# Performance work log

Hardware: AMD Instinct MI355X
Metric: run time of the kernel (lower is better)

## Reference

```python
import math
import jax, jax.numpy as jnp
from jax import lax
import numpy as np

D_MODEL = 1024
BATCH = 1
SEQ = 16384
DEPTH = 1

EPS = 1e-6
SSM_WIDTH = 512
SSM_GROUP = 16
SSM_GROUPS = SSM_WIDTH // SSM_GROUP
SSM_STATE = 64
DT_MIN = 1e-3
DT_MAX = 1e-1
NSA_HEADS = 8
NSA_KV_HEADS = 2
GQA_RATIO = NSA_HEADS // NSA_KV_HEADS
HEAD_DIM = 64
NSA_WIDTH = NSA_HEADS * HEAD_DIM
KV_WIDTH = NSA_KV_HEADS * HEAD_DIM
CMP_LEN = 32
CMP_STRIDE = 16
CMP_HIDDEN = 256
SLC_LEN = 64
N_SEL = 16
N_LOCAL = 2
WINDOW = 512
Q_BLOCK = 128
BIG = 1e4
REL_BUCKETS = 32
REL_MAX_DIST = 128
D_FF = -(-8 * D_MODEL // (3 * 256)) * 256

IN_SIZES = [SSM_WIDTH, NSA_WIDTH] + [KV_WIDTH] * 6 + [3 * NSA_HEADS, 2 * D_MODEL]
IN_COLS = sum(IN_SIZES)
IN_SPLITS = [int(v) for v in np.cumsum(IN_SIZES)[:-1]]


def rmsnorm(x, g):
    x32 = x.astype(jnp.float32)
    y = x32 * lax.rsqrt(jnp.mean(x32 * x32, axis=-1, keepdims=True) + EPS)
    return (y * g.astype(jnp.float32)).astype(x.dtype)


def masked_softmax(logits, mask):
    l = jnp.where(mask, logits.astype(jnp.float32), -1e30)
    m = jnp.max(l, axis=-1, keepdims=True)
    p = jnp.exp(l - m) * mask
    return p / jnp.maximum(jnp.sum(p, axis=-1, keepdims=True), 1e-30)


def t5_bucket(dist):
    n = jnp.maximum(dist, 0)
    max_exact = REL_BUCKETS // 2
    nf = jnp.maximum(n, 1).astype(jnp.float32)
    large = max_exact + (jnp.log(nf / max_exact) / math.log(REL_MAX_DIST / max_exact)
                         * (REL_BUCKETS - max_exact)).astype(jnp.int32)
    large = jnp.minimum(large, REL_BUCKETS - 1)
    return jnp.where(n < max_exact, n, large)


def head_bias(rel_bias, dist):
    b = rel_bias.astype(jnp.float32)[t5_bucket(dist)]
    b = b.reshape(dist.shape + (NSA_KV_HEADS, GQA_RATIO))
    return jnp.transpose(b, (2, 3, 0, 1))


def s5_mixer(u, a_re, a_im, log_dt, b_re, b_im, c_re, c_im, d, w_glu):
    bsz, s, _ = u.shape
    f32 = jnp.float32
    lam = lax.complex(a_re.astype(f32), a_im.astype(f32))
    dt = jnp.exp(log_dt.astype(f32))[:, None]
    lam_bar = jnp.exp(lam * dt)
    b = lax.complex(b_re.astype(f32), b_im.astype(f32))
    b_bar = ((lam_bar - 1.0) / lam)[..., None] * b
    c = lax.complex(c_re.astype(f32), c_im.astype(f32))
    ug = u.astype(f32).reshape(bsz, s, SSM_GROUPS, SSM_GROUP)
    bu = jnp.einsum("bsgc,gpc->bsgp", ug.astype(jnp.complex64), b_bar)
    a = jnp.broadcast_to(lam_bar, bu.shape)

    def combine(e1, e2):
        a1, x1 = e1
        a2, x2 = e2
        return a1 * a2, a2 * x1 + x2

    _, states = lax.associative_scan(combine, (a, bu), axis=1)
    y = jnp.einsum("bsgp,gcp->bsgc", states, c).real \
        + d.astype(f32).reshape(SSM_GROUPS, SSM_GROUP) * ug
    y = y.reshape(bsz, s, SSM_WIDTH).astype(u.dtype)
    z = jax.nn.gelu(y)
    return z * jax.nn.sigmoid(z @ w_glu)


def compress(k, pos, w1, w2):
    bsz, s = k.shape[0], k.shape[1]
    n_cmp = (s - CMP_LEN) // CMP_STRIDE + 1
    idx = np.arange(n_cmp)[:, None] * CMP_STRIDE + np.arange(CMP_LEN)[None, :]
    blocks = k[:, idx] + pos[None, None, :, None, :]
    blocks = jnp.transpose(blocks, (0, 1, 3, 2, 4)).reshape(bsz, n_cmp, NSA_KV_HEADS, CMP_LEN * HEAD_DIM)
    return jax.nn.gelu(blocks @ w1) @ w2


def nsa_mixer(q, kc, vc, ks, vs, kw, vw, gates, rel_bias):
    bsz, s = q.shape[0], q.shape[1]
    n_cmp = kc.shape[1]
    n_slc = s // SLC_LEN
    n_sel = min(N_SEL, n_slc)
    n_qblk = s // Q_BLOCK
    cmp_end = jnp.asarray(np.arange(n_cmp) * CMP_STRIDE + CMP_LEN - 1, dtype=jnp.int32)
    ratio = SLC_LEN // CMP_STRIDE
    front = CMP_LEN // CMP_STRIDE - 1
    w_ov = [float(v) for v in np.convolve(np.ones(ratio), np.ones(CMP_LEN // CMP_STRIDE))]
    back = ratio * n_slc + len(w_ov) - 1 - front - n_cmp
    ks_t = jnp.transpose(ks.reshape(bsz, n_slc, SLC_LEN, NSA_KV_HEADS, HEAD_DIM), (0, 3, 1, 2, 4))
    vs_t = jnp.transpose(vs.reshape(bsz, n_slc, SLC_LEN, NSA_KV_HEADS, HEAD_DIM), (0, 3, 1, 2, 4))
    pad_w = ((0, 0), (WINDOW, 0), (0, 0), (0, 0))
    kw_pad = jnp.pad(kw, pad_w)
    vw_pad = jnp.pad(vw, pad_w)
    tab_t = rel_bias.astype(jnp.float32).T.reshape(NSA_KV_HEADS, GQA_RATIO, REL_BUCKETS)
    bi = jnp.arange(bsz).reshape(bsz, 1, 1, 1)
    gi = jnp.arange(NSA_KV_HEADS).reshape(1, NSA_KV_HEADS, 1, 1)
    gi6 = jnp.arange(NSA_KV_HEADS).reshape(1, NSA_KV_HEADS, 1, 1, 1, 1)
    ri6 = jnp.arange(GQA_RATIO).reshape(1, 1, GQA_RATIO, 1, 1, 1)
    blk = jnp.arange(n_slc)

    def block(i):
        s0 = i * Q_BLOCK
        t = s0 + jnp.arange(Q_BLOCK)
        qb = lax.dynamic_slice_in_dim(q, s0, Q_BLOCK, axis=1)
        gb = lax.dynamic_slice_in_dim(gates, s0, Q_BLOCK, axis=1)
        dist_c = t[:, None] - cmp_end[None, :]
        logit_c = jnp.einsum("bqgrd,bngd->bgrqn", qb, kc) + head_bias(rel_bias, dist_c)
        p_c = masked_softmax(logit_c, dist_c >= 0)
        o_c = jnp.einsum("bgrqn,bngd->bqgrd", p_c.astype(vc.dtype), vc)
        imp = jnp.pad(p_c.sum(axis=2), ((0, 0), (0, 0), (0, 0), (front, back)))
        p_slc = sum(w_ov[o] * imp[..., o:o + ratio * n_slc:ratio] for o in range(len(w_ov)))
        cur = t // SLC_LEN
        valid = blk[None, :] <= cur[:, None]
        forced = valid & ((blk[None, :] == 0) | (blk[None, :] >= cur[:, None] - (N_LOCAL - 1)))
        score = jnp.where(forced, BIG, jnp.where(valid, p_slc, -BIG))
        _, sel = lax.top_k(score, n_sel)
        ks_g = ks_t[bi, gi, sel]
        vs_g = vs_t[bi, gi, sel]
        pos_s = sel[..., None] * SLC_LEN + jnp.arange(SLC_LEN)
        dist_s = t[None, None, :, None, None] - pos_s
        bias_s = tab_t[gi6, ri6, t5_bucket(dist_s)[:, :, None]]
        logit_s = jnp.einsum("bqgrd,bgqksd->bgrqks", qb, ks_g) + bias_s
        kflat = n_sel * SLC_LEN
        p_s = masked_softmax(logit_s.reshape(bsz, NSA_KV_HEADS, GQA_RATIO, Q_BLOCK, kflat),
                             (dist_s >= 0).reshape(bsz, NSA_KV_HEADS, 1, Q_BLOCK, kflat))
        o_s = jnp.einsum("bgrqk,bgqkd->bqgrd", p_s.astype(vs.dtype),
                         vs_g.reshape(bsz, NSA_KV_HEADS, Q_BLOCK, kflat, HEAD_DIM))
        kwb = lax.dynamic_slice_in_dim(kw_pad, s0, WINDOW + Q_BLOCK, axis=1)
        vwb = lax.dynamic_slice_in_dim(vw_pad, s0, WINDOW + Q_BLOCK, axis=1)
        pos_w = s0 - WINDOW + jnp.arange(WINDOW + Q_BLOCK)
        dist_w = t[:, None] - pos_w[None, :]
        mask_w = (dist_w >= 0) & (dist_w < WINDOW) & (pos_w[None, :] >= 0)
        logit_w = jnp.einsum("bqgrd,bkgd->bgrqk", qb, kwb) + head_bias(rel_bias, dist_w)
        p_w = masked_softmax(logit_w, mask_w)
        o_w = jnp.einsum("bgrqk,bkgd->bqgrd", p_w.astype(vw.dtype), vwb)
        o = gb[..., 0:1] * o_c + gb[..., 1:2] * o_s + gb[..., 2:3] * o_w
        return o.reshape(bsz, Q_BLOCK, NSA_WIDTH)

    out = lax.map(block, jnp.arange(n_qblk))
    return jnp.transpose(out, (1, 0, 2, 3)).reshape(bsz, s, NSA_WIDTH)


def setup_inputs(seed: int = 0) -> dict:
    key = jax.random.key(seed)
    ks = jax.random.split(key, 32)
    nrm = lambda k, shape, scale: jax.random.normal(k, shape, jnp.float32) * scale
    L = DEPTH
    n_idx = jnp.arange(SSM_STATE, dtype=jnp.float32)
    return {
        "x": nrm(ks[0], (BATCH, SEQ, D_MODEL), 1.0),
        "norm_mix_g": 1.0 + nrm(ks[1], (L, D_MODEL), 0.01),
        "w_in": nrm(ks[2], (L, D_MODEL, IN_COLS), D_MODEL ** -0.5),
        "ssm_a_re": -0.5 + nrm(ks[3], (L, SSM_GROUPS, SSM_STATE), 0.01),
        "ssm_a_im": math.pi * n_idx + nrm(ks[4], (L, SSM_GROUPS, SSM_STATE), 0.01),
        "ssm_log_dt": jax.random.uniform(ks[5], (L, SSM_GROUPS), jnp.float32,
                                         math.log(DT_MIN), math.log(DT_MAX)),
        "ssm_b_re": nrm(ks[6], (L, SSM_GROUPS, SSM_STATE, SSM_GROUP), (2 * SSM_GROUP) ** -0.5),
        "ssm_b_im": nrm(ks[7], (L, SSM_GROUPS, SSM_STATE, SSM_GROUP), (2 * SSM_GROUP) ** -0.5),
        "ssm_c_re": nrm(ks[8], (L, SSM_GROUPS, SSM_GROUP, SSM_STATE), SSM_STATE ** -0.5),
        "ssm_c_im": nrm(ks[9], (L, SSM_GROUPS, SSM_GROUP, SSM_STATE), SSM_STATE ** -0.5),
        "ssm_d": nrm(ks[10], (L, SSM_WIDTH), 1.0),
        "ssm_w_glu": nrm(ks[11], (L, SSM_WIDTH, SSM_WIDTH), SSM_WIDTH ** -0.5),
        "w_up_ssm": nrm(ks[12], (L, SSM_WIDTH, D_MODEL), SSM_WIDTH ** -0.5),
        "cmp_pos_k": nrm(ks[13], (L, CMP_LEN, HEAD_DIM), 0.1),
        "cmp_pos_v": nrm(ks[14], (L, CMP_LEN, HEAD_DIM), 0.1),
        "cmp_w1_k": nrm(ks[15], (L, CMP_LEN * HEAD_DIM, CMP_HIDDEN), (CMP_LEN * HEAD_DIM) ** -0.5),
        "cmp_w2_k": nrm(ks[16], (L, CMP_HIDDEN, HEAD_DIM), CMP_HIDDEN ** -0.5),
        "cmp_w1_v": nrm(ks[17], (L, CMP_LEN * HEAD_DIM, CMP_HIDDEN), (CMP_LEN * HEAD_DIM) ** -0.5),
        "cmp_w2_v": nrm(ks[18], (L, CMP_HIDDEN, HEAD_DIM), CMP_HIDDEN ** -0.5),
        "rel_bias": nrm(ks[19], (REL_BUCKETS, NSA_HEADS), 0.5),
        "w_up_nsa": nrm(ks[20], (L, NSA_WIDTH, D_MODEL), NSA_WIDTH ** -0.5),
        "w_out": nrm(ks[21], (L, D_MODEL, D_MODEL), D_MODEL ** -0.5),
        "norm_ffn_g": 1.0 + nrm(ks[22], (L, D_MODEL), 0.01),
        "w_ffn_gate": nrm(ks[23], (L, D_MODEL, D_FF), D_MODEL ** -0.5),
        "w_ffn_up": nrm(ks[24], (L, D_MODEL, D_FF), D_MODEL ** -0.5),
        "w_ffn_down": nrm(ks[25], (L, D_FF, D_MODEL), D_FF ** -0.5),
        "norm_final_g": 1.0 + nrm(ks[26], (D_MODEL,), 0.01),
    }


def reference(x, norm_mix_g, w_in, ssm_a_re, ssm_a_im, ssm_log_dt, ssm_b_re, ssm_b_im,
              ssm_c_re, ssm_c_im, ssm_d, ssm_w_glu, w_up_ssm, cmp_pos_k, cmp_pos_v,
              cmp_w1_k, cmp_w2_k, cmp_w1_v, cmp_w2_v, rel_bias, w_up_nsa, w_out,
              norm_ffn_g, w_ffn_gate, w_ffn_up, w_ffn_down, norm_final_g):
    bsz, s, _ = x.shape
    kv_shape = (bsz, s, NSA_KV_HEADS, HEAD_DIM)
    for l in range(DEPTH):
        h = rmsnorm(x, norm_mix_g[l])
# ... rest of the reference not shown
```

## Files before the change

kernel.hip:

```cpp
#include <hip/hip_runtime.h>
#include <hip/hip_cooperative_groups.h>
#include <cstdio>
#include <cstdint>
namespace cg = cooperative_groups;

#ifndef MK_N_LAUNCHES
#define MK_N_LAUNCHES 1
#endif

namespace pg8 {
#define PG8_LAS __attribute__((address_space(3)))
typedef unsigned short bf16_t;
typedef short bf16x8 __attribute__((ext_vector_type(8)));
typedef float f32x4 __attribute__((ext_vector_type(4)));
typedef unsigned u32x4 __attribute__((ext_vector_type(4)));
constexpr int BM = 256, BK = 64, HALF = 128, HTB = HALF * BK * 2, STAGE_BYTES = 8 * HTB, NXCD = 8, WGM = 8;

__host__ __device__ __forceinline__ int lds_byte(int r, int c) { const int st = (r >> 4) * 2 + (c >> 5), rr = r & 15, cc = c & 31, ob = rr * 64 + cc * 2; return st * 1024 + (ob ^ (((ob >> 9) & 1) << 5)); }
__host__ __device__ __forceinline__ void stage_rc(int b, int& R, int& C) { const int st = b / 1024, sb = b % 1024, swz = sb ^ (((sb >> 9) & 1) << 5); R = (st >> 1) * 16 + swz / 64; C = (st & 1) * 32 + (swz % 64) / 2; }
__host__ __device__ __forceinline__ int perm32(int rho) { const int n = rho >> 4, i = rho & 15; return 8 * (i >> 2) + 4 * n + (i & 3); }

struct Unit { int pm, pn, ks, seg; };
struct Gemm { const bf16_t* A; const bf16_t* Bt; int M, N, K, ld; const bf16_t* A2; const bf16_t* Bt2; };

// ... 581 lines not shown
__device__ __forceinline__ float xmax16(float v) { auto r = __builtin_amdgcn_permlane16_swap(__float_as_uint(v), __float_as_uint(v), false, false); return fmaxf(__uint_as_float(r[0]), __uint_as_float(r[1])); }
__device__ __forceinline__ float xsum16(float v) { auto r = __builtin_amdgcn_permlane16_swap(__float_as_uint(v), __float_as_uint(v), false, false); return __uint_as_float(r[0]) + __uint_as_float(r[1]); }
__device__ __forceinline__ float max16(const f32x16& a) {
    const float m0 = fmaxf(fmaxf(a[0], a[1]), fmaxf(a[2], a[3])), m1 = fmaxf(fmaxf(a[4], a[5]), fmaxf(a[6], a[7])), m2 = fmaxf(fmaxf(a[8], a[9]), fmaxf(a[10], a[11])), m3 = fmaxf(fmaxf(a[12], a[13]), fmaxf(a[14], a[15]));
    return fmaxf(fmaxf(m0, m1), fmaxf(m2, m3)); }
__device__ __forceinline__ float sum16(const f32x16& a) {
    const float s0 = (a[0] + a[1]) + (a[2] + a[3]), s1 = (a[4] + a[5]) + (a[6] + a[7]), s2 = (a[8] + a[9]) + (a[10] + a[11]), s3 = (a[12] + a[13]) + (a[14] + a[15]);
    return (s0 + s1) + (s2 + s3); }
__device__ __forceinline__ int fenc(float f) { int k = __float_as_int(f); return k ^ ((k >> 31) & 0x7fffffff); }
__device__ __forceinline__ float fdec(int k) { return __int_as_float(k ^ ((k >> 31) & 0x7fffffff)); }
#define MFMA32(a, b, c) __builtin_amdgcn_mfma_f32_32x32x16_bf16((a), (b), (c), 0, 0, 0)
#define MFMA16(a, b, c) __builtin_amdgcn_mfma_f32_16x16x32_bf16((a), (b), (c), 0, 0, 0)
#define DPPI(x, ctrl) __builtin_amdgcn_update_dpp(0, (x), (ctrl), 0xF, 0xF, false)

struct AttnPtrs { const bf16* Q; const bf16* KCB; const bf16x8* VTC; const bf16* KW; const bf16x8* VTW; const bf16* KS; const bf16x8* VTS; const bf16* GN; bf16* O; };

__device__ __forceinline__ void attn_stageA(const AttnPtrs& P, int lane, int wave, int tile0, int g, LAS unsigned char* lds) {
    const int hi = lane >> 5, c32 = lane & 31, ti = c32 >> 2, hr = c32 & 3, h = g * 4 + hr, t0 = tile0 + 8 * wave, t = t0 + ti;
    LAS float* scores = (LAS float*)(lds + AT_SC) + (8 * wave) * SCS; const LAS float* BT = (const LAS float*)(lds + AT_BT); LAS int* sel = (LAS int*)(lds + AT_SEL) + (8 * wave) * 16;
    for (int k = lane; k < 8 * SCS / 4; k += 64) ((LAS f32x4*)scores)[k] = (f32x4){0.f, 0.f, 0.f, 0.f};
    bf16x8 bq[4];
#pragma unroll
    for (int ks = 0; ks < 4; ++ks) bq[ks] = *(const bf16x8*)(P.Q + (size_t)t * 512 + h * 64 + 16 * ks + 8 * hi);
    const float cb = BT[h * 128 + 127];
    const float g0 = bf2f(P.GN[(size_t)t * 32 + h * 3 + 0]), g2 = bf2f(P.GN[(size_t)t * 32 + h * 3 + 2]);
    {   LAS float* XR = (LAS float*)(lds + AT_LIST);
        for (int i = wave * 64 + lane; i < 4 * XRN; i += NWAVES * 64) { const int hh = i / XRN, d = 575 - (i - hh * XRN); XR[i] = (d < 0 || d >= 512) ? -1e30f : BT[(g * 4 + hh) * 128 + min(d, 127)]; } }
    LDS_WAIT();
    const int tid = wave * 64 + lane; LAS unsigned char* tb = lds + AT_TILE;
    const int ldrow = tid >> 3, ldch = tid & 7; const unsigned stoff = (tid < 256) ? (unsigned)(ldrow * 128 + ((ldch ^ (ldrow & 7)) << 4)) : (unsigned)(8192 + (tid - 256) * 16);
    const unsigned kof = (unsigned)(c32 * 128), ksw = (unsigned)(c32 & 7);
#define KFRAG(buf, ks) (*(const LAS bf16x8*)(tb + (buf) * 4096 + kof + ((((ks) * 2 + hi) ^ ksw) << 4)))
#define VFRAG(buf, f) (*(const LAS bf16x8*)(tb + 8192 + (buf) * 4096 + ((f) * 64 + lane) * 16))
#define STAGE_LOAD(Kp, kmax, VTp, gmax, n0v) ((tid < 256) ? *(const v4u*)((Kp) + (size_t)min((n0v) + ldrow, (kmax)) * 64 + ldch * 8) : *(const v4u*)((VTp) + (size_t)min((n0v) >> 5, (gmax)) * 256 + (tid - 256)))
#define STAGE_WRITE(v, buf) (*(LAS v4u*)(tb + (buf) * 4096 + stoff) = (v))
#define PVACC(o0v, o1v, buf, a) do { const bf16x8 p0_ = pack8(a[0], a[1], a[2], a[3], a[4], a[5], a[6], a[7]), p1_ = pack8(a[8], a[9], a[10], a[11], a[12], a[13], a[14], a[15]); \
        o0v = MFMA32(VFRAG(buf, 0), p0_, o0v); o0v = MFMA32(VFRAG(buf, 1), p1_, o0v); o1v = MFMA32(VFRAG(buf, 2), p0_, o1v); o1v = MFMA32(VFRAG(buf, 3), p1_, o1v); } while (0)
    constexpr float SM_THR = 8.0f;
#define REF_EVENT(a, mref, started, d, fs) { const float tm_ = xmax32(max16(a)); const bool need_ = started ? (tm_ > SM_THR) : (tm_ > -1e29f); d = 0.f; fs = 1.f; \
        if (__any(need_)) { d = need_ ? tm_ : 0.f; fs = (need_ && started) ? __builtin_amdgcn_exp2f(-d) : 1.f; mref += d; started = started || need_; _Pragma("unroll") for (int r = 0; r < 16; ++r) a[r] -= d; } }
    const int ncb = (tile0 + 63 >= 31) ? min((tile0 + 63 - 31) / 16 + 1, NCMP) : 0, ntc = (ncb + 31) >> 5;
    const int nfar = (t0 >= 144) ? (t0 - 144) / 16 + 1 : 0;
#define CSCORE(a, buf, n0v, farv, refv) do { { const float ini_ = ((farv) ? cb : 0.f) - (refv); _Pragma("unroll") for (int r = 0; r < 16; ++r) a[r] = ini_; } \
        _Pragma("unroll") for (int ks = 0; ks < 4; ++ks) a = MFMA32(KFRAG(buf, ks), bq[ks], a); \
        if (!(farv)) { _Pragma("unroll") for (int r = 0; r < 16; ++r) { const int dist = t - (16 * ((n0v) + crow(r, hi)) + 31); const float bt = BT[h * 128 + min(max(dist, 0), 127)]; a[r] = dist >= 0 ? a[r] + bt : -1e30f; } } } while (0)
#define STAGE_PROLOGUE(Kp, kmax, VTp, gmax, nbase, ntl) v4u RA, RB; { RA = STAGE_LOAD(Kp, kmax, VTp, gmax, nbase); STAGE_WRITE(RA, 0); RB = STAGE_LOAD(Kp, kmax, VTp, gmax, (nbase) + 32 * min(1, (ntl) - 1)); __syncthreads(); }
    float mc = 0.f, lc = 0.f; bool stc = false;
    if (ntc > 0) {
        STAGE_PROLOGUE(P.KCB, 1023, P.VTC, 31, 0, ntc)
#define C1STEP(iv, BUF, RL, RW) { const int i = (iv); if (i >= ntc) break; const int n0 = 32 * i; RL = STAGE_LOAD(P.KCB, 1023, P.VTC, 31, 32 * min(i + 2, ntc - 1)); \
            const bool far = (n0 + 32 <= nfar); f32x16 a; CSCORE(a, BUF, n0, far, mc); \
            float d_, fs_; REF_EVENT(a, mc, stc, d_, fs_) lc *= fs_; \
            _Pragma("unroll") for (int r = 0; r < 16; ++r) a[r] = __builtin_amdgcn_exp2f(a[r]); \
            lc += xsum32(sum16(a)); STAGE_WRITE(RW, (BUF) ^ 1); __syncthreads(); }
        for (int ib = 0; ; ib += 2) { C1STEP(ib, 0, RA, RB) C1STEP(ib + 1, 1, RB, RA) }
#undef C1STEP
    }
    {   const float invl = 1.0f / fmaxf(lc, 1e-30f); f32x16 oc0 = {}, oc1 = {}; float carry = 0.f;
#define CIMP(a, n0v) do { float mq[4], cq[4]; \
            _Pragma("unroll") for (int qg = 0; qg < 4; ++qg) { float mv = (2.0f * (a[4 * qg] + a[4 * qg + 1] + a[4 * qg + 2]) + a[4 * qg + 3]) * invl, cv = a[4 * qg + 3] * invl; \
                mv += __int_as_float(DPPI(__float_as_int(mv), 0xB1)); mv += __int_as_float(DPPI(__float_as_int(mv), 0x4E)); \
                cv += __int_as_float(DPPI(__float_as_int(cv), 0xB1)); cv += __int_as_float(DPPI(__float_as_int(cv), 0x4E)); mq[qg] = mv; cq[qg] = cv; } \
            float oth[4]; \
            _Pragma("unroll") for (int qg = 0; qg < 4; ++qg) { auto rr = __builtin_amdgcn_permlane32_swap(__float_as_uint(cq[qg]), __float_as_uint(cq[qg]), false, false); oth[qg] = __uint_as_float(hi ? rr[0] : rr[1]); } \
            _Pragma("unroll") for (int qg = 0; qg < 4; ++qg) { const float tot = mq[qg] + (hi ? oth[qg] : (qg ? oth[qg - 1] : carry)); if (hr == 0) scores[ti * SCS + (((n0v) + 8 * qg + 4 * hi) >> 2)] = tot; } \
            carry = oth[3]; } while (0)
        if (ntc > 0) {
            STAGE_PROLOGUE(P.KCB, 1023, P.VTC, 31, 0, ntc)
// ... 47 lines not shown
    LDS_WAIT();
    {   const int cur = tile0 >> 6, i = lane >> 3, s8 = lane & 7;
        if (cur + 1 <= 16) { for (int e = lane; e < 8 * 16; e += 64) sel[e] = e & 15; }
        else {
            float sv[32];
#pragma unroll
            for (int k = 0; k < 32; ++k) { const int j = s8 + 8 * k; sv[k] = (j >= 1 && j <= cur - 2) ? scores[i * SCS + j] : -3e38f; }
            if (s8 == 0) { sel[i * 16 + 0] = 0; sel[i * 16 + 1] = cur - 1; sel[i * 16 + 2] = cur; }
            for (int it = 3; it < 16; ++it) {
                float bv = sv[0]; int bj = s8;
#pragma unroll
                for (int k = 1; k < 32; ++k) if (sv[k] > bv) { bv = sv[k]; bj = s8 + 8 * k; }
#define SEL_STEP(ctrl) { const float ov = __int_as_float(DPPI(__float_as_int(bv), ctrl)); const int oj = DPPI(bj, ctrl); if (ov > bv || (ov == bv && oj < bj)) { bv = ov; bj = oj; } }
                SEL_STEP(0xB1) SEL_STEP(0x4E) SEL_STEP(0x141)
#undef SEL_STEP
                if (s8 == 0) sel[i * 16 + it] = bj;
#pragma unroll
                for (int k = 0; k < 32; ++k) if (bj == s8 + 8 * k) sv[k] = -3e38f;
            }
        }
    }
}

__device__ __forceinline__ void s_scores(const bf16x8 (&kf)[8], const bf16x8 q0, const bf16x8 q1, bool cst, float cbs, const LAS float* BT, int hs, int tt, int j, int q, f32x4 (&sa)[4]) {
#pragma unroll
    for (int mt = 0; mt < 4; ++mt) { const float ini = cst ? cbs : 0.f; sa[mt] = (f32x4){ini, ini, ini, ini}; sa[mt] = MFMA16(kf[mt * 2], q0, sa[mt]); sa[mt] = MFMA16(kf[mt * 2 + 1], q1, sa[mt]); }
    if (!cst) {
#pragma unroll
        for (int mt = 0; mt < 4; ++mt)
#pragma unroll
            for (int r = 0; r < 4; ++r) { const int dist = tt - (64 * j + 16 * mt + 4 * q + r); const float bt = BT[hs * 128 + min(max(dist, 0), 127)]; sa[mt][r] = dist >= 0 ? sa[mt][r] + bt : -1e30f; } }
}
template <bool MASKED> __device__ __forceinline__ void s_softmax(f32x4 (&sa)[4], float& tm, float& ls) {
    tm = sa[0][0];
#pragma unroll
    for (int mt = 0; mt < 4; ++mt)
#pragma unroll
        for (int r = 0; r < 4; ++r) tm = fmaxf(tm, sa[mt][r]);
    tm = xmax32(xmax16(tm)); ls = 0.f;
#pragma unroll
    for (int mt = 0; mt < 4; ++mt)
#pragma unroll
        for (int r = 0; r < 4; ++r) { const float e = __builtin_amdgcn_exp2f(sa[mt][r] - tm); sa[mt][r] = (!MASKED || sa[mt][r] > -1e29f) ? e : 0.f; ls += sa[mt][r]; }
    ls = xsum32(xsum16(ls));
}
__device__ __forceinline__ void load_kf(const AttnPtrs& P, int lane, int j, bf16x8 (&kf)[8]) {
    const bf16* kp = P.KS + (size_t)(64 * j + (lane & 15)) * 64 + 8 * (lane >> 4);
#pragma unroll
    for (int mt = 0; mt < 4; ++mt) { kf[mt * 2] = *(const bf16x8*)(kp + (size_t)mt * 16 * 64); kf[mt * 2 + 1] = *(const bf16x8*)(kp + (size_t)mt * 16 * 64 + 32); }
}
__device__ __forceinline__ void load_vf(const AttnPtrs& P, int lane, int j, bf16x8 (&vf)[8]) {
    const bf16x8* vt = P.VTS + (size_t)j * 8 * 64 + lane;
#pragma unroll
    for (int e = 0; e < 8; ++e) vf[e] = vt[e * 64];
}
__device__ __forceinline__ void s_chunk(const bf16x8 (&kf)[8], const bf16x8 (&vf)[8], int j, int ch, int n, bool cst, float cbs, const LAS float* BT, const LAS unsigned short* list,
                                        const LAS unsigned char* qt, unsigned char* slab, int tile0, int c, int q, int hd, int hs) {
    const int sidx = 4 * ch + (c >> 2); const bool valid = sidx < n; const int sl = (int)list[j * 64 + (valid ? sidx : 0)]; const int tokl = sl / 13, r = tokl * 4 + hd;
    const LAS unsigned char* qr = qt + r * 128; const bf16x8 q0 = *(const LAS bf16x8*)(qr + ((q ^ (r & 7)) << 4)), q1 = *(const LAS bf16x8*)(qr + (((q + 4) ^ (r & 7)) << 4));
    f32x4 sa[4]; s_scores(kf, q0, q1, cst, cbs, BT, hs, tile0 + tokl, j, q, sa);
    float tm, ls; s_softmax<false>(sa, tm, ls);
    const bf16x8 p0 = pack8(sa[0][0], sa[0][1], sa[0][2], sa[0][3], sa[1][0], sa[1][1], sa[1][2], sa[1][3]), p1 = pack8(sa[2][0], sa[2][1], sa[2][2], sa[2][3], sa[3][0], sa[3][1], sa[3][2], sa[3][3]);
    unsigned char* po = slab + ((size_t)(sl * 4 + hd) * 64 + 16 * q) * 2;
    unsigned pw[8];
#pragma unroll
    for (int dt = 0; dt < 4; ++dt) { f32x4 oa = {0.f, 0.f, 0.f, 0.f}; oa = MFMA16(vf[dt * 2], p0, oa); oa = MFMA16(vf[dt * 2 + 1], p1, oa); pw[2 * dt] = cvt_pk_bf16(oa[0], oa[1]); pw[2 * dt + 1] = cvt_pk_bf16(oa[2], oa[3]); }
    if (valid) { *(v4u*)po = (v4u){pw[0], pw[1], pw[2], pw[3]}; *(v4u*)(po + 16) = (v4u){pw[4], pw[5], pw[6], pw[7]}; }
    if (valid && q == 0) *(f32x2*)(slab + PML_OFF + (size_t)(sl * 4 + hd) * 8) = (f32x2){tm, ls};
}
__device__ __forceinline__ void attn_stageB(const AttnPtrs& P, int lane, int wave, int tile0, int g, LAS unsigned char* lds, unsigned char* slab) {
    const int T = tile0 >> 6, c = lane & 15, q = lane >> 4, hd = c & 3, hs = g * 4 + hd;
    if (T <= 15) return;
    LAS unsigned* cnt = (LAS unsigned*)(lds + AT_CNT); const LAS unsigned short* list = (const LAS unsigned short*)(lds + AT_LIST); const LAS float* BT = (const LAS float*)(lds + AT_BT);
    const LAS unsigned char* qt = lds + AT_SC;
    const float cbs = BT[hs * 128 + 127];
#define GRAB_ISSUE(tv) { tv = 0; if (lane == 0) tv = (int)__hip_atomic_fetch_add(&cnt[0], 1u, __ATOMIC_RELAXED, __HIP_MEMORY_SCOPE_WORKGROUP); }
#define GRAB_TAKE(tv, jv, nv) { jv = (int)__builtin_amdgcn_readfirstlane(tv) + 1; nv = 0; if (jv <= T - 2) nv = (int)__builtin_amdgcn_readfirstlane((int)cnt[jv]); }
    bf16x8 KA[8], VA[8], KB[8], VB[8];
    int jc, nc, jn, nn;
    { int t0_, t1_; GRAB_ISSUE(t0_) GRAB_ISSUE(t1_) GRAB_TAKE(t0_, jc, nc) if (jc > T - 2) return; GRAB_TAKE(t1_, jn, nn) }
    load_kf(P, lane, jc, KA); load_vf(P, lane, jc, VA);
    load_kf(P, lane, min(jn, T - 2), KB); load_vf(P, lane, min(jn, T - 2), VB);
#define BSTEP(KX, VX) { int t2_; GRAB_ISSUE(t2_) \
        { const bool cst = (jc <= T - 3);        \
          if (nc > 0) s_chunk(KX, VX, jc, 0, nc, cst, cbs, BT, list, qt, slab, tile0, c, q, hd, hs); \
          if (nc > 4) s_chunk(KX, VX, jc, 1, nc, cst, cbs, BT, list, qt, slab, tile0, c, q, hd, hs); \
          if (nc > 8) { _Pragma("unroll 1") for (int ch = 2; 4 * ch < nc; ++ch) s_chunk(KX, VX, jc, ch, nc, cst, cbs, BT, list, qt, slab, tile0, c, q, hd, hs); } } \
        int j2_, n2_; GRAB_TAKE(t2_, j2_, n2_) \
        load_kf(P, lane, min(j2_, T - 2), KX); load_vf(P, lane, min(j2_, T - 2), VX); \
        jc = jn; nc = nn; jn = j2_; nn = n2_; }
    do { BSTEP(KA, VA) BSTEP(KB, VB) } while (jc <= T - 2);
#undef BSTEP
#undef GRAB_ISSUE
#undef GRAB_TAKE
}
struct SState { float M, L; f32x4 O[4]; };
__device__ __forceinline__ void s_merge(SState& st, float m, float l, const f32x4 (&o)[4]) {
    const float mn = fmaxf(st.M, m), a0 = __builtin_amdgcn_exp2f(st.M - mn), a1 = __builtin_amdgcn_exp2f(m - mn);
    st.L = st.L * a0 + l * a1; st.M = mn;
#pragma unroll
    for (int dt = 0; dt < 4; ++dt) st.O[dt] = st.O[dt] * a0 + o[dt] * a1;
}
__device__ __forceinline__ void attn_stageC_forced(const AttnPtrs& P, int lane, int wave, int tile0, int g, LAS unsigned char* lds, SState (&st)[2]) {
    const int T = tile0 >> 6, c = lane & 15, q = lane >> 4, hd = c & 3, hs = g * 4 + hd; const LAS float* BT = (const LAS float*)(lds + AT_BT); const float cbs = BT[hs * 128 + 127];
    bf16x8 q0[2], q1[2];
#pragma unroll
    for (int k = 0; k < 2; ++k) { const int tt = tile0 + 8 * wave + 4 * k + (c >> 2); q0[k] = *(const bf16x8*)(P.Q + (size_t)tt * 512 + hs * 64 + 8 * q); q1[k] = *(const bf16x8*)(P.Q + (size_t)tt * 512 + hs * 64 + 32 + 8 * q);
        st[k].M = -1e30f; st[k].L = 0.f;
#pragma unroll
        for (int dt = 0; dt < 4; ++dt) st[k].O[dt] = (f32x4){0.f, 0.f, 0.f, 0.f}; }
    const int nf = T <= 15 ? T + 1 : 3;
    auto fblk = [&](int it) -> int { return T <= 15 ? it : (it == 0 ? 0 : (it == 1 ? T - 1 : T)); };
    bf16x8 kf[8], vf[8]; load_kf(P, lane, fblk(0), kf); load_vf(P, lane, fblk(0), vf);
#pragma unroll 1
    for (int it = 0; it < nf; ++it) { const int j = fblk(it);
        bf16x8 kn[8]; load_kf(P, lane, fblk(min(it + 1, nf - 1)), kn);
        const bool cst = (j <= T - 3);
#pragma unroll
        for (int k = 0; k < 2; ++k) { const int tt = tile0 + 8 * wave + 4 * k + (c >> 2);
            f32x4 sa[4]; s_scores(kf, q0[k], q1[k], cst, cbs, BT, hs, tt, j, q, sa);
            float tm, ls; s_softmax<true>(sa, tm, ls);
            const bf16x8 p0 = pack8(sa[0][0], sa[0][1], sa[0][2], sa[0][3], sa[1][0], sa[1][1], sa[1][2], sa[1][3]), p1 = pack8(sa[2][0], sa[2][1], sa[2][2], sa[2][3], sa[3][0], sa[3][1], sa[3][2], sa[3][3]);
            f32x4 ob[4];
#pragma unroll
            for (int dt = 0; dt < 4; ++dt) { ob[dt] = (f32x4){0.f, 0.f, 0.f, 0.f}; ob[dt] = MFMA16(vf[dt * 2], p0, ob[dt]); ob[dt] = MFMA16(vf[dt * 2 + 1], p1, ob[dt]); }
            s_merge(st[k], tm, ls, ob); }
#pragma unroll
        for (int e = 0; e < 8; ++e) kf[e] = kn[e];
        if (it + 1 < nf) load_vf(P, lane, fblk(it + 1), vf);
    }
}
__device__ __forceinline__ void attn_stageC_merge(const AttnPtrs& P, int lane, int wave, int tile0, int g, LAS unsigned char* lds, const unsigned char* slab, SState (&st)[2]) {
    const int T = tile0 >> 6, c = lane & 15, q = lane >> 4, hd = c & 3, hs = g * 4 + hd;
#pragma unroll
    for (int k = 0; k < 2; ++k) { const int tok = 8 * wave + 4 * k + (c >> 2), tt = tile0 + tok;
        if (T > 15) {
#pragma unroll
            for (int b0 = 0; b0 < 13; b0 += 7) {
                f32x2 mlv[7]; v4u ow[7][2];
#pragma unroll
                for (int bb = 0; bb < 7; ++bb) if (b0 + bb < 13) { const int sl = tok * 13 + b0 + bb;
                    mlv[bb] = *(const f32x2*)(slab + PML_OFF + (size_t)(sl * 4 + hd) * 8);
                    const unsigned char* po = slab + ((size_t)(sl * 4 + hd) * 64 + 16 * q) * 2; ow[bb][0] = *(const v4u*)po; ow[bb][1] = *(const v4u*)(po + 16); }
#pragma unroll
                for (int bb = 0; bb < 7; ++bb) if (b0 + bb < 13) { f32x4 ob[4];
                    ob[0] = (f32x4){bflo(ow[bb][0].x), bfhi(ow[bb][0].x), bflo(ow[bb][0].y), bfhi(ow[bb][0].y)}; ob[1] = (f32x4){bflo(ow[bb][0].z), bfhi(ow[bb][0].z), bflo(ow[bb][0].w), bfhi(ow[bb][0].w)};
                    ob[2] = (f32x4){bflo(ow[bb][1].x), bfhi(ow[bb][1].x), bflo(ow[bb][1].y), bfhi(ow[bb][1].y)}; ob[3] = (f32x4){bflo(ow[bb][1].z), bfhi(ow[bb][1].z), bflo(ow[bb][1].w), bfhi(ow[bb][1].w)};
                    s_merge(st[k], mlv[bb].x, mlv[bb].y, ob); } } }
        const float g1 = bf2f(P.GN[(size_t)tt * 32 + hs * 3 + 1]) / fmaxf(st[k].L, 1e-30f);
        LAS unsigned char* park = lds + AT_PARK + ((tok * 4 + hd) * 64 + 4 * q) * 2;
#pragma unroll
        for (int dt = 0; dt < 4; ++dt) { const unsigned long long w = *(const LAS unsigned long long*)(park + dt * 32); const unsigned lo = (unsigned)w, hw = (unsigned)(w >> 32);
            const unsigned o0 = cvt_pk_bf16(bflo(lo) + g1 * st[k].O[dt][0], bfhi(lo) + g1 * st[k].O[dt][1]), o1 = cvt_pk_bf16(bflo(hw) + g1 * st[k].O[dt][2], bfhi(hw) + g1 * st[k].O[dt][3]);
            *(LAS unsigned long long*)(park + dt * 32) = (unsigned long long)o0 | ((unsigned long long)o1 << 32); } }
    LDS_WAIT();
#pragma unroll
    for (int e = 0; e < 4; ++e) { const int idx = lane + 64 * e, tokl = idx >> 5, piece = idx & 31;
        *(v4u*)((unsigned char*)P.O + (size_t)(tile0 + 8 * wave + tokl) * 1024 + g * 512 + piece * 16) = *(const LAS v4u*)(lds + AT_PARK + (8 * wave + tokl) * 512 + piece * 16); }
    LDS_WAIT();
}
__device__ __forceinline__ void attn_tile(const Frame& F, unsigned char* ws, int tile, int g, unsigned soff) {
    int lane = F.lane; asm volatile("" : "+v"(lane));
    const int wave = F.wave, tile0 = tile * 64, T = tile; LAS unsigned char* lds = F.lds;
    if (F.tid < 256) ((LAS unsigned*)(lds + AT_CNT))[F.tid] = 0u;
    AttnPtrs P;
    {   const bf16* KVH = (const bf16*)(ws + WS_KVH);
        P.Q = (const bf16*)(ws + WS_Q); P.KCB = (const bf16*)(ws + WS_KCB) + (size_t)g * 1024 * 64; P.VTC = (const bf16x8*)(ws + WS_VTC) + (size_t)g * 32 * 4 * 64;
        P.KW = KVH + (size_t)(8 + g) * S * 64; P.VTW = (const bf16x8*)(ws + WS_VTW) + (size_t)g * 512 * 4 * 64; P.GN = (const bf16*)(ws + WS_GN);
        P.KS = nullptr; P.VTS = nullptr; P.O = nullptr; }
    attn_stageA(P, lane, wave, tile0, g, lds);
    __syncthreads();
    unsigned char* ws2 = ws;
    {   const bf16* KVH = (const bf16*)(ws2 + WS_KVH);
        P.Q = (const bf16*)(ws2 + WS_Q); P.KS = KVH + (size_t)(4 + g) * S * 64; P.VTS = (const bf16x8*)(ws2 + WS_VTS) + (size_t)g * 256 * 8 * 64; P.GN = (const bf16*)(ws2 + WS_GN); P.O = (bf16*)(ws2 + WS_O);
        P.KCB = nullptr; P.VTC = nullptr; P.KW = nullptr; P.VTW = nullptr; }
    unsigned char* slab = ((blockIdx.x < 128) ? (unsigned char*)F.out : ws2 + WS_PSLAB) + soff;
    if (T > 15) {
        LAS unsigned* cnt = (LAS unsigned*)(lds + AT_CNT); LAS unsigned short* list = (LAS unsigned short*)(lds + AT_LIST); const LAS int* sel = (const LAS int*)(lds + AT_SEL);
        const int tok = F.tid >> 3;
        v4u qv[4];
#pragma unroll
        for (int e = 0; e < 4; ++e) { const int idx = F.tid + 512 * e, row = idx >> 3, piece = idx & 7; qv[e] = *(const v4u*)((const unsigned char*)P.Q + (size_t)(tile0 + (row >> 2)) * 1024 + g * 512 + (row & 3) * 128 + piece * 16); }
#pragma unroll
        for (int e = 0; e < 2; ++e) { const int b = (F.tid & 7) * 2 + e;
            if (b >= 3) { const int j = sel[tok * 16 + b]; const unsigned pos = __hip_atomic_fetch_add(&cnt[j], 1u, __ATOMIC_RELAXED, __HIP_MEMORY_SCOPE_WORKGROUP); list[j * 64 + pos] = (unsigned short)(tok * 13 + b - 3); } }
#pragma unroll
        for (int e = 0; e < 4; ++e) { const int idx = F.tid + 512 * e, row = idx >> 3, piece = idx & 7; *(LAS v4u*)(lds + AT_SC + row * 128 + ((piece ^ (row & 7)) << 4)) = qv[e]; }
        __syncthreads(); }
    attn_stageB(P, lane, wave, tile0, g, lds, slab);
    SState st[2];
    attn_stageC_forced(P, lane, wave, tile0, g, lds, st);
    asm volatile("s_waitcnt vmcnt(0)" ::: "memory");
    __syncthreads();
    __builtin_amdgcn_fence(__ATOMIC_ACQUIRE, "agent");
    attn_stageC_merge(P, lane, wave, tile0, g, lds, slab, st);
    __syncthreads();
}

#define XB_TMO      128
#define XB_XCNT(j)  (256  + 64 * (j))
#define XB_XSUB(j)  (1280 + 64 * (j))
#define XB_XGEN(j)  (2304 + 64 * (j))
#define XB_TOP      3328
#define XB_TOPGEN   3392
#define XCD_BAR_WORDS 3456
#define XB_SPIN_CAP (1u << 22)
__device__ __forceinline__ unsigned xb_ld(unsigned* p)              { return __hip_atomic_load(p, __ATOMIC_RELAXED, __HIP_MEMORY_SCOPE_AGENT); }
__device__ __forceinline__ unsigned xb_add(unsigned* p, unsigned v) { return __hip_atomic_fetch_add(p, v, __ATOMIC_RELAXED, __HIP_MEMORY_SCOPE_AGENT); }
__device__ __forceinline__ unsigned xb_xcc_id() { return (unsigned)__builtin_amdgcn_s_getreg((3 << 11) | 20) & 0xFu; }
#define XB_SPIN(cond, bar) do { unsigned _sp = 0; while (cond) { __builtin_amdgcn_s_sleep(1); \
    if ((++_sp & 255u) == 0u) { if (xb_ld(&(bar)[XB_TMO])) break; if (_sp > XB_SPIN_CAP) { atomicAdd(&(bar)[XB_TMO], 1u); break; } } } } while (0)
struct XcdBarrier { unsigned* bar; unsigned x; volatile LAS unsigned* st; };
__device__ __forceinline__ XcdBarrier xcd_barrier_post(unsigned* bar, volatile LAS unsigned* st) {
    XcdBarrier b; b.bar = bar; b.x = xb_xcc_id(); b.st = st;
// ... 70 lines not shown
    }
    SEAM(1);
    if (IN(2)) { REFRESH();
        for (int u = F.gw; u < 64 * 32; u += F.ngw) s5_unit<false>(F, args, u >> 5, u & 31, F.lds + F.wave * 16384, F.lds + 131072 + F.wave * 2048);
        __syncthreads();
        pg8::Gemm g{(const bf16*)(ws + WS_KVH), (const bf16*)(ws + WS_WC1), 4096, 1024, 1024 / CMP_KS, 1024}; pg8::CmpOrder So{F.G, (int)blockIdx.x, CMP_KS};
        EpiCmp E{F.out};
        pg8::gemm_phase<EpiCmp, pg8::CmpOrder>(F.lds, g, So, E);
    }
    SEAM(2);
    if (IN(3)) { REFRESH();
        for (int u = F.gw; u < 64 * 32; u += F.ngw) s5_unit<true>(F, args, u >> 5, u & 31, F.lds + F.wave * 16384, F.lds + 131072 + F.wave * 2048);
        for (int u0 = 0; u0 < 4 * 1024; u0 += F.ngw) { const int u = u0 + F.gw; const int kvb = (u0 + (int)blockIdx.x * NWAVES) >> 11;
            __syncthreads();
            { const float* w2 = kvb ? args.in[18] : args.in[16]; LAS f32x4* wd = (LAS f32x4*)(F.lds + 8 * 2048); for (int e = F.tid; e < 256 * 64 / 4; e += NWAVES * 64) wd[e] = ((const f32x4*)w2)[e]; }
            __syncthreads();
            if (u < 4 * 1024) { const int kvg = u >> 10, n = u & 1023; cmp_l2_unit(F, args, kvg >> 1, kvg & 1, n, (LAS float*)(F.lds + F.wave * 2048), (const LAS float*)(F.lds + 8 * 2048)); } }
        __syncthreads();
        for (int u = F.gw; u < 2 * 512; u += F.ngw) vtw_item(F, u >> 9, u & 511, (LAS unsigned short*)(F.lds + 81920 + F.wave * 8192));
        for (int u = F.gw; u < 2 * 256; u += F.ngw) vts_item(F, u >> 8, u & 255, (LAS unsigned short*)(F.lds + 81920 + F.wave * 8192));
    }
    SEAM(3);
    if (IN(4)) { REFRESH();
        LAS float* BT = (LAS float*)(F.lds + AT_BT);
        for (int i = F.tid; i < 8 * 128; i += NWAVES * 64) { const int h = i >> 7, d = i & 127;
            int bk = d; if (d >= 16) { bk = 16 + (int)(logf((float)d * (1.0f / 16.0f)) / 2.0794415416798357f * 16.0f); if (bk > 31) bk = 31; }
            BT[i] = args.in[19][bk * 8 + h] * 1.4426950408889634f; }
        __syncthreads();
        for (int u = blockIdx.x; u < 256; u += F.G) {
#pragma unroll 1
            for (int g = 0; g < 2; ++g) { const int ta = ((u & 7) << 5) | (u >> 3);
                const int tile = g ? 255 - ta : ta;
                const unsigned soff = (unsigned)__builtin_amdgcn_readfirstlane((int)((blockIdx.x & 127u) * (unsigned)PSLAB));
                attn_tile(F, ws, tile, g, soff); } }
    }
    SEAM(4);
    if (IN(5)) { REFRESH();
        pg8::Gemm g{(const bf16*)(ws + WS_Z), (const bf16*)(ws + WS_WGLU), S, 512, 512, 512}; pg8::StaticOrder So; So.init(S, 512, F.G, (int)blockIdx.x);
        EpiGlu E{(const bf16*)(ws + WS_Z), (bf16*)(ws + WS_ZG)};
        pg8::gemm_phase<EpiGlu, pg8::StaticOrder>(F.lds, g, So, E);
    }
    SEAM(5);
    if (IN(6)) { REFRESH();
        pg8::TwoSegOrder So; So.init(S, 1024, F.G, (int)blockIdx.x);
        pg8::Gemm g{(const bf16*)(ws + WS_ZG), (const bf16*)(ws + WS_WA), S, 1024, 512, 512, (const bf16*)(ws + WS_O), (const bf16*)(ws + WS_WB)}; EpiMix2 E{(const bf16*)(ws + WS_G), (bf16*)(ws + WS_MIX)};
        pg8::gemm_phase<EpiMix2, pg8::TwoSegOrder>(F.lds, g, So, E);
    }
    SEAM(6);
    if (IN(7)) { REFRESH();
        pg8::Gemm g{(const bf16*)(ws + WS_MIX), (const bf16*)(ws + WS_WOUT), S, 1024, 1024, 1024}; pg8::StaticOrder So; So.init(S, 1024, F.G, (int)blockIdx.x);
        EpiResNorm E{args.in[0], F.out, (bf16*)(ws + WS_XN), (float*)(ws + WS_SSP), (LAS float*)(F.lds + pg8::STAGE_BYTES)};
        pg8::gemm_phase<EpiResNorm, pg8::StaticOrder>(F.lds, g, So, E);
    }
    SEAM(7);
    if (IN(9)) { REFRESH();
        pg8::Gemm g{(const bf16*)(ws + WS_XN), (const bf16*)(ws + WS_WGU), S, 2 * DFF, 1024, 1024}; pg8::StaticOrder So; So.init(S, 2 * DFF, F.G, (int)blockIdx.x);
        EpiFfn E{(bf16*)(ws + WS_H), (const float*)(ws + WS_SSP)};
// ... 40 lines not shown
```

Before: 1.050 ms.

## Use per-group padded bias table with baked-in causal mask; stage forced KV blocks in LDS

Replaces the shared 8x128 bias table with a per-KV-group 4x256 table indexed by reversed distance, in which negative distances already hold -1e30. This lets score computation drop clamping and causal-select branches, and lets the bias preinitialise the MFMA accumulator. The forced selection blocks (first, previous and current) are preloaded into LDS during tile setup and consumed from there when the tile index exceeds 15. The merge loop is fully unrolled over all 13 partials. In exchange, the bias table is rebuilt, including logf calls, on every tile with an extra barrier, and register pressure rises.

Result: no change. 1.037 ms (-1.3%).

```diff
diff --git a/kernel.hip b/kernel.hip
--- a/kernel.hip
+++ b/kernel.hip
@@ -627,10 +627,10 @@
     bf16x8 bq[4];
 #pragma unroll
     for (int ks = 0; ks < 4; ++ks) bq[ks] = *(const bf16x8*)(P.Q + (size_t)t * 512 + h * 64 + 16 * ks + 8 * hi);
-    const float cb = BT[h * 128 + 127];
+    const float cb = BT[hr * 256 + 64];
     const float g0 = bf2f(P.GN[(size_t)t * 32 + h * 3 + 0]), g2 = bf2f(P.GN[(size_t)t * 32 + h * 3 + 2]);
     {   LAS float* XR = (LAS float*)(lds + AT_LIST);
-        for (int i = wave * 64 + lane; i < 4 * XRN; i += NWAVES * 64) { const int hh = i / XRN, d = 575 - (i - hh * XRN); XR[i] = (d < 0 || d >= 512) ? -1e30f : BT[(g * 4 + hh) * 128 + min(d, 127)]; } }
+        for (int i = wave * 64 + lane; i < 4 * XRN; i += NWAVES * 64) { const int hh = i / XRN, d = 575 - (i - hh * XRN); XR[i] = (d < 0 || d >= 512) ? -1e30f : BT[hh * 256 + 191 - min(d, 127)]; } }
     LDS_WAIT();
     const int tid = wave * 64 + lane; LAS unsigned char* tb = lds + AT_TILE;
     const int ldrow = tid >> 3, ldch = tid & 7; const unsigned stoff = (tid < 256) ? (unsigned)(ldrow * 128 + ((ldch ^ (ldrow & 7)) << 4)) : (unsigned)(8192 + (tid - 256) * 16);
@@ -648,7 +648,7 @@
     const int nfar = (t0 >= 144) ? (t0 - 144) / 16 + 1 : 0;
 #define CSCORE(a, buf, n0v, farv, refv) do { { const float ini_ = ((farv) ? cb : 0.f) - (refv); _Pragma("unroll") for (int r = 0; r < 16; ++r) a[r] = ini_; } \
         _Pragma("unroll") for (int ks = 0; ks < 4; ++ks) a = MFMA32(KFRAG(buf, ks), bq[ks], a); \
-        if (!(farv)) { _Pragma("unroll") for (int r = 0; r < 16; ++r) { const int dist = t - (16 * ((n0v) + crow(r, hi)) + 31); const float bt = BT[h * 128 + min(max(dist, 0), 127)]; a[r] = dist >= 0 ? a[r] + bt : -1e30f; } } } while (0)
+        if (!(farv)) { _Pragma("unroll") for (int r = 0; r < 16; ++r) { const int dist = t - (16 * ((n0v) + crow(r, hi)) + 31); a[r] += BT[hr * 256 + 191 - max(min(dist, 127), -1)]; } } } while (0)
 #define STAGE_PROLOGUE(Kp, kmax, VTp, gmax, nbase, ntl) v4u RA, RB; { RA = STAGE_LOAD(Kp, kmax, VTp, gmax, nbase); STAGE_WRITE(RA, 0); RB = STAGE_LOAD(Kp, kmax, VTp, gmax, (nbase) + 32 * min(1, (ntl) - 1)); __syncthreads(); }
     float mc = 0.f, lc = 0.f; bool stc = false;
     if (ntc > 0) {
@@ -742,14 +742,17 @@
     }
 }
 
-__device__ __forceinline__ void s_scores(const bf16x8 (&kf)[8], const bf16x8 q0, const bf16x8 q1, bool cst, float cbs, const LAS float* BT, int hs, int tt, int j, int q, f32x4 (&sa)[4]) {
-#pragma unroll
-    for (int mt = 0; mt < 4; ++mt) { const float ini = cst ? cbs : 0.f; sa[mt] = (f32x4){ini, ini, ini, ini}; sa[mt] = MFMA16(kf[mt * 2], q0, sa[mt]); sa[mt] = MFMA16(kf[mt * 2 + 1], q1, sa[mt]); }
-    if (!cst) {
+__device__ __forceinline__ void s_scores(const bf16x8 (&kf)[8], const bf16x8 q0, const bf16x8 q1, bool cst, float cbs, const LAS float* BT, int hd, int tt, int j, int q, f32x4 (&sa)[4]) {
+    if (cst) {
+#pragma unroll
+        for (int mt = 0; mt < 4; ++mt) sa[mt] = (f32x4){cbs, cbs, cbs, cbs}; }
+    else { const LAS float* xb = BT + hd * 256 + (191 - tt + 64 * j + 4 * q);
 #pragma unroll
         for (int mt = 0; mt < 4; ++mt)
 #pragma unroll
-            for (int r = 0; r < 4; ++r) { const int dist = tt - (64 * j + 16 * mt + 4 * q + r); const float bt = BT[hs * 128 + min(max(dist, 0), 127)]; sa[mt][r] = dist >= 0 ? sa[mt][r] + bt : -1e30f; } }
+            for (int r = 0; r < 4; ++r) sa[mt][r] = xb[16 * mt + r]; }
+#pragma unroll
+    for (int mt = 0; mt < 4; ++mt) { sa[mt] = MFMA16(kf[mt * 2], q0, sa[mt]); sa[mt] = MFMA16(kf[mt * 2 + 1], q1, sa[mt]); }
 }
 template <bool MASKED> __device__ __forceinline__ void s_softmax(f32x4 (&sa)[4], float& tm, float& ls) {
     tm = sa[0][0];
@@ -778,7 +781,7 @@
                                         const LAS unsigned char* qt, unsigned char* slab, int tile0, int c, int q, int hd, int hs) {
     const int sidx = 4 * ch + (c >> 2); const bool valid = sidx < n; const int sl = (int)list[j * 64 + (valid ? sidx : 0)]; const int tokl = sl / 13, r = tokl * 4 + hd;
     const LAS unsigned char* qr = qt + r * 128; const bf16x8 q0 = *(const LAS bf16x8*)(qr + ((q ^ (r & 7)) << 4)), q1 = *(const LAS bf16x8*)(qr + (((q + 4) ^ (r & 7)) << 4));
-    f32x4 sa[4]; s_scores(kf, q0, q1, cst, cbs, BT, hs, tile0 + tokl, j, q, sa);
+    f32x4 sa[4]; s_scores(kf, q0, q1, cst, cbs, BT, hd, tile0 + tokl, j, q, sa);
     float tm, ls; s_softmax<false>(sa, tm, ls);
     const bf16x8 p0 = pack8(sa[0][0], sa[0][1], sa[0][2], sa[0][3], sa[1][0], sa[1][1], sa[1][2], sa[1][3]), p1 = pack8(sa[2][0], sa[2][1], sa[2][2], sa[2][3], sa[3][0], sa[3][1], sa[3][2], sa[3][3]);
     unsigned char* po = slab + ((size_t)(sl * 4 + hd) * 64 + 16 * q) * 2;
@@ -793,7 +796,7 @@
     if (T <= 15) return;
     LAS unsigned* cnt = (LAS unsigned*)(lds + AT_CNT); const LAS unsigned short* list = (const LAS unsigned short*)(lds + AT_LIST); const LAS float* BT = (const LAS float*)(lds + AT_BT);
     const LAS unsigned char* qt = lds + AT_SC;
-    const float cbs = BT[hs * 128 + 127];
+    const float cbs = BT[hd * 256 + 64];
 #define GRAB_ISSUE(tv) { tv = 0; if (lane == 0) tv = (int)__hip_atomic_fetch_add(&cnt[0], 1u, __ATOMIC_RELAXED, __HIP_MEMORY_SCOPE_WORKGROUP); }
 #define GRAB_TAKE(tv, jv, nv) { jv = (int)__builtin_amdgcn_readfirstlane(tv) + 1; nv = 0; if (jv <= T - 2) nv = (int)__builtin_amdgcn_readfirstlane((int)cnt[jv]); }
     bf16x8 KA[8], VA[8], KB[8], VB[8];
@@ -822,7 +825,7 @@
     for (int dt = 0; dt < 4; ++dt) st.O[dt] = st.O[dt] * a0 + o[dt] * a1;
 }
 __device__ __forceinline__ void attn_stageC_forced(const AttnPtrs& P, int lane, int wave, int tile0, int g, LAS unsigned char* lds, SState (&st)[2]) {
-    const int T = tile0 >> 6, c = lane & 15, q = lane >> 4, hd = c & 3, hs = g * 4 + hd; const LAS float* BT = (const LAS float*)(lds + AT_BT); const float cbs = BT[hs * 128 + 127];
+    const int T = tile0 >> 6, c = lane & 15, q = lane >> 4, hd = c & 3, hs = g * 4 + hd; const LAS float* BT = (const LAS float*)(lds + AT_BT); const float cbs = BT[hd * 256 + 64];
     bf16x8 q0[2], q1[2];
 #pragma unroll
     for (int k = 0; k < 2; ++k) { const int tt = tile0 + 8 * wave + 4 * k + (c >> 2); q0[k] = *(const bf16x8*)(P.Q + (size_t)tt * 512 + hs * 64 + 8 * q); q1[k] = *(const bf16x8*)(P.Q + (size_t)tt * 512 + hs * 64 + 32 + 8 * q);
@@ -838,7 +841,7 @@
         const bool cst = (j <= T - 3);
 #pragma unroll
         for (int k = 0; k < 2; ++k) { const int tt = tile0 + 8 * wave + 4 * k + (c >> 2);
-            f32x4 sa[4]; s_scores(kf, q0[k], q1[k], cst, cbs, BT, hs, tt, j, q, sa);
+            f32x4 sa[4]; s_scores(kf, q0[k], q1[k], cst, cbs, BT, hd, tt, j, q, sa);
             float tm, ls; s_softmax<true>(sa, tm, ls);
             const bf16x8 p0 = pack8(sa[0][0], sa[0][1], sa[0][2], sa[0][3], sa[1][0], sa[1][1], sa[1][2], sa[1][3]), p1 = pack8(sa[2][0], sa[2][1], sa[2][2], sa[2][3], sa[3][0], sa[3][1], sa[3][2], sa[3][3]);
             f32x4 ob[4];
@@ -850,20 +853,47 @@
         if (it + 1 < nf) load_vf(P, lane, fblk(it + 1), vf);
     }
 }
+__device__ __forceinline__ void attn_stageC_forced_lds(const AttnPtrs& P, int lane, int wave, int tile0, int g, LAS unsigned char* lds, SState (&st)[2]) {
+    const int T = tile0 >> 6, c = lane & 15, q = lane >> 4, hd = c & 3, hs = g * 4 + hd; const LAS float* BT = (const LAS float*)(lds + AT_BT); const float cbs = BT[hd * 256 + 64];
+    bf16x8 q0[2], q1[2];
+#pragma unroll
+    for (int k = 0; k < 2; ++k) { const int r = (8 * wave + 4 * k + (c >> 2)) * 4 + hd; const LAS unsigned char* qr = lds + AT_SC + r * 128;
+        q0[k] = *(const LAS bf16x8*)(qr + ((q ^ (r & 7)) << 4)); q1[k] = *(const LAS bf16x8*)(qr + (((q + 4) ^ (r & 7)) << 4));
+        st[k].M = -1e30f; st[k].L = 0.f;
+#pragma unroll
+        for (int dt = 0; dt < 4; ++dt) st[k].O[dt] = (f32x4){0.f, 0.f, 0.f, 0.f}; }
+#pragma unroll
+    for (int it = 0; it < 3; ++it) { const int j = it == 0 ? 0 : (it == 1 ? T - 1 : T); const LAS unsigned char* fb = lds + (it == 2 ? AT_TILE : AT_SC + 32768 + 16384 * it);
+        bf16x8 kf[8], vf[8];
+#pragma unroll
+        for (int mt = 0; mt < 4; ++mt) { const int row = 16 * mt + c; kf[mt * 2] = *(const LAS bf16x8*)(fb + row * 128 + ((q ^ (row & 7)) << 4)); kf[mt * 2 + 1] = *(const LAS bf16x8*)(fb + row * 128 + (((q + 4) ^ (row & 7)) << 4)); }
+#pragma unroll
+        for (int e = 0; e < 8; ++e) vf[e] = *(const LAS bf16x8*)(fb + 8192 + (e * 64 + lane) * 16);
+        const bool cst = (it == 0);
+#pragma unroll
+        for (int k = 0; k < 2; ++k) { const int tt = tile0 + 8 * wave + 4 * k + (c >> 2);
+            f32x4 sa[4]; s_scores(kf, q0[k], q1[k], cst, cbs, BT, hd, tt, j, q, sa);
+            float tm, ls; s_softmax<true>(sa, tm, ls);
+            const bf16x8 p0 = pack8(sa[0][0], sa[0][1], sa[0][2], sa[0][3], sa[1][0], sa[1][1], sa[1][2], sa[1][3]), p1 = pack8(sa[2][0], sa[2][1], sa[2][2], sa[2][3], sa[3][0], sa[3][1], sa[3][2], sa[3][3]);
+            f32x4 ob[4];
+#pragma unroll
+            for (int dt = 0; dt < 4; ++dt) { ob[dt] = (f32x4){0.f, 0.f, 0.f, 0.f}; ob[dt] = MFMA16(vf[dt * 2], p0, ob[dt]); ob[dt] = MFMA16(vf[dt * 2 + 1], p1, ob[dt]); }
+            s_merge(st[k], tm, ls, ob); } }
+}
 __device__ __forceinline__ void attn_stageC_merge(const AttnPtrs& P, int lane, int wave, int tile0, int g, LAS unsigned char* lds, const unsigned char* slab, SState (&st)[2]) {
     const int T = tile0 >> 6, c = lane & 15, q = lane >> 4, hd = c & 3, hs = g * 4 + hd;
 #pragma unroll
     for (int k = 0; k < 2; ++k) { const int tok = 8 * wave + 4 * k + (c >> 2), tt = tile0 + tok;
         if (T > 15) {
 #pragma unroll
-            for (int b0 = 0; b0 < 13; b0 += 7) {
-                f32x2 mlv[7]; v4u ow[7][2];
-#pragma unroll
-                for (int bb = 0; bb < 7; ++bb) if (b0 + bb < 13) { const int sl = tok * 13 + b0 + bb;
+            for (int b0 = 0; b0 < 13; b0 += 13) {
+                f32x2 mlv[13]; v4u ow[13][2];
+#pragma unroll
+                for (int bb = 0; bb < 13; ++bb) if (b0 + bb < 13) { const int sl = tok * 13 + b0 + bb;
                     mlv[bb] = *(const f32x2*)(slab + PML_OFF + (size_t)(sl * 4 + hd) * 8);
                     const unsigned char* po = slab + ((size_t)(sl * 4 + hd) * 64 + 16 * q) * 2; ow[bb][0] = *(const v4u*)po; ow[bb][1] = *(const v4u*)(po + 16); }
 #pragma unroll
-                for (int bb = 0; bb < 7; ++bb) if (b0 + bb < 13) { f32x4 ob[4];
+                for (int bb = 0; bb < 13; ++bb) if (b0 + bb < 13) { f32x4 ob[4];
                     ob[0] = (f32x4){bflo(ow[bb][0].x), bfhi(ow[bb][0].x), bflo(ow[bb][0].y), bfhi(ow[bb][0].y)}; ob[1] = (f32x4){bflo(ow[bb][0].z), bfhi(ow[bb][0].z), bflo(ow[bb][0].w), bfhi(ow[bb][0].w)};
                     ob[2] = (f32x4){bflo(ow[bb][1].x), bfhi(ow[bb][1].x), bflo(ow[bb][1].y), bfhi(ow[bb][1].y)}; ob[3] = (f32x4){bflo(ow[bb][1].z), bfhi(ow[bb][1].z), bflo(ow[bb][1].w), bfhi(ow[bb][1].w)};
                     s_merge(st[k], mlv[bb].x, mlv[bb].y, ob); } } }
@@ -879,10 +909,16 @@
         *(v4u*)((unsigned char*)P.O + (size_t)(tile0 + 8 * wave + tokl) * 1024 + g * 512 + piece * 16) = *(const LAS v4u*)(lds + AT_PARK + (8 * wave + tokl) * 512 + piece * 16); }
     LDS_WAIT();
 }
-__device__ __forceinline__ void attn_tile(const Frame& F, unsigned char* ws, int tile, int g, unsigned soff) {
+__device__ __forceinline__ void attn_tile(const Frame& F, unsigned char* ws, const float* pbias, int tile, int g, unsigned soff) {
     int lane = F.lane; asm volatile("" : "+v"(lane));
     const int wave = F.wave, tile0 = tile * 64, T = tile; LAS unsigned char* lds = F.lds;
     if (F.tid < 256) ((LAS unsigned*)(lds + AT_CNT))[F.tid] = 0u;
+    {   LAS float* BT = (LAS float*)(lds + AT_BT);
+        for (int i = F.tid; i < 4 * 256; i += NWAVES * 64) { const int hh = i >> 8, d = 191 - (i & 255); float v = -1e30f;
+            if (d >= 0) { const int dd = min(d, 127); int bk = dd; if (dd >= 16) { bk = 16 + (int)(logf((float)dd * (1.0f / 16.0f)) / 2.0794415416798357f * 16.0f); if (bk > 31) bk = 31; }
+                v = pbias[bk * 8 + g * 4 + hh] * 1.4426950408889634f; }
+            BT[i] = v; } }
+    __syncthreads();
     AttnPtrs P;
     {   const bf16* KVH = (const bf16*)(ws + WS_KVH);
         P.Q = (const bf16*)(ws + WS_Q); P.KCB = (const bf16*)(ws + WS_KCB) + (size_t)g * 1024 * 64; P.VTC = (const bf16x8*)(ws + WS_VTC) + (size_t)g * 32 * 4 * 64;
@@ -906,10 +942,16 @@
             if (b >= 3) { const int j = sel[tok * 16 + b]; const unsigned pos = __hip_atomic_fetch_add(&cnt[j], 1u, __ATOMIC_RELAXED, __HIP_MEMORY_SCOPE_WORKGROUP); list[j * 64 + pos] = (unsigned short)(tok * 13 + b - 3); } }
 #pragma unroll
         for (int e = 0; e < 4; ++e) { const int idx = F.tid + 512 * e, row = idx >> 3, piece = idx & 7; *(LAS v4u*)(lds + AT_SC + row * 128 + ((piece ^ (row & 7)) << 4)) = qv[e]; }
+        {   v4u fk[3], fv[3];
+#pragma unroll
+            for (int e = 0; e < 3; ++e) { const int j = e == 0 ? 0 : (e == 1 ? T - 1 : T); fk[e] = *(const v4u*)((const unsigned char*)P.KS + (size_t)j * 8192 + F.tid * 16); fv[e] = *(const v4u*)((const unsigned char*)P.VTS + (size_t)j * 8192 + F.tid * 16); }
+            const int row = F.tid >> 3, piece = F.tid & 7;
+#pragma unroll
+            for (int e = 0; e < 3; ++e) { LAS unsigned char* fb = lds + (e == 2 ? AT_TILE : AT_SC + 32768 + 16384 * e); *(LAS v4u*)(fb + row * 128 + ((piece ^ (row & 7)) << 4)) = fk[e]; *(LAS v4u*)(fb + 8192 + F.tid * 16) = fv[e]; } }
         __syncthreads(); }
     attn_stageB(P, lane, wave, tile0, g, lds, slab);
     SState st[2];
-    attn_stageC_forced(P, lane, wave, tile0, g, lds, st);
+    if (T > 15) attn_stageC_forced_lds(P, lane, wave, tile0, g, lds, st); else attn_stageC_forced(P, lane, wave, tile0, g, lds, st);
     asm volatile("s_waitcnt vmcnt(0)" ::: "memory");
     __syncthreads();
     __builtin_amdgcn_fence(__ATOMIC_ACQUIRE, "agent");
@@ -1026,17 +1068,12 @@
     }
     SEAM(3);
     if (IN(4)) { REFRESH();
-        LAS float* BT = (LAS float*)(F.lds + AT_BT);
-        for (int i = F.tid; i < 8 * 128; i += NWAVES * 64) { const int h = i >> 7, d = i & 127;
-            int bk = d; if (d >= 16) { bk = 16 + (int)(logf((float)d * (1.0f / 16.0f)) / 2.0794415416798357f * 16.0f); if (bk > 31) bk = 31; }
-            BT[i] = args.in[19][bk * 8 + h] * 1.4426950408889634f; }
-        __syncthreads();
         for (int u = blockIdx.x; u < 256; u += F.G) {
 #pragma unroll 1
             for (int g = 0; g < 2; ++g) { const int ta = ((u & 7) << 5) | (u >> 3);
                 const int tile = g ? 255 - ta : ta;
                 const unsigned soff = (unsigned)__builtin_amdgcn_readfirstlane((int)((blockIdx.x & 127u) * (unsigned)PSLAB));
-                attn_tile(F, ws, tile, g, soff); } }
+                attn_tile(F, ws, args.in[19], tile, g, soff); } }
     }
     SEAM(4);
     if (IN(5)) { REFRESH();
```
